# Kernel tuning notes

Measured on AMD Instinct MI355X. Metric: run time of the kernel, lower is better.

## Reference

```python
"""One inference step of a hybrid streaming encoder layer stack (DEPTH layers).

Each layer uses parallel head groups (Hymba-style) with sandwich RMSNorm:
  hn = RMSNorm(x); z = hn @ w_in  (one combined projection, columns split into
  [rglru gate | rglru input | gmlp u | gmlp v]);
  mixer A: causal depthwise conv (width 4) + RG-LRU over 8 block-diagonal heads, * gelu(gate);
  mixer B: gMLP spatial gating over 4 head groups, chunks of 128 positions, chunk-causal
           (64-frame blocks) masked 128x128 position-mixing matrix per head group;
  per-group output RMSNorm, concat, single output projection w_o, post-RMSNorm, residual add;
  channel mixer: up-projection -> causal depthwise conv (width 3) -> GeGLU -> down-projection,
  pre/post RMSNorm, residual add.

Inputs:
  x_prompt       (BATCH, SEQ, D_MODEL)       first SEQ frames of new streams (positions 0..SEQ-1)
  x_sample       (DEC_BATCH, DEC_SEQ, D_MODEL) next frames of running streams (positions PAST_LEN..)
  state_lru_h    (DEPTH, DEC_BATCH, D_A)     RG-LRU hidden state after PAST_LEN frames
  state_lru_conv (DEPTH, DEC_BATCH, 3, D_A)  last 3 pre-conv RG-LRU input rows
  state_ffn_conv (DEPTH, DEC_BATCH, 2, 2*D_FF) last 2 up-projected FFN rows
  weights with a leading DEPTH axis.
Outputs (tuple):
  y_prompt              (BATCH, SEQ, D_MODEL)
  y_sample              (DEC_BATCH, DEC_SEQ, D_MODEL)
  new_lru_h_prompt      (DEPTH, BATCH, D_A)
  new_lru_conv_prompt   (DEPTH, BATCH, 3, D_A)
  new_ffn_conv_prompt   (DEPTH, BATCH, 2, 2*D_FF)
  new_lru_h_sample      (DEPTH, DEC_BATCH, D_A)
  new_lru_conv_sample   (DEPTH, DEC_BATCH, 3, D_A)
  new_ffn_conv_sample   (DEPTH, DEC_BATCH, 2, 2*D_FF)
  new_gmlp_v_sample     (DEPTH, DEC_BATCH, DEC_SEQ, D_B)  normalised v rows of the new 128-chunk
"""
import jax, jax.numpy as jnp
from jax import lax

D_MODEL = 1024
BATCH = 8
SEQ = 2048
DEPTH = 1
DEC_BATCH = 16
DEC_SEQ = 64

CHUNK = 64
D_MIX = D_MODEL
D_A = D_MIX // 2
D_B = D_MIX - D_A
A_HEADS = 8
A_HEAD_DIM = D_A // A_HEADS
B_HEADS = 4
B_HEAD_DIM = D_B // B_HEADS
GMLP_CHUNK = 128
LRU_CONV = 4
LRU_C = 8.0
D_FF = 3 * D_MODEL
FFN_CONV = 3
D_IN = 2 * D_A + 2 * D_B
EPS = 1e-6


def rmsnorm(x, g):
    xf = x.astype(jnp.float32)
    y = xf * lax.rsqrt(jnp.mean(xf * xf, axis=-1, keepdims=True) + EPS) * g.astype(jnp.float32)
    return y.astype(x.dtype)


def layernorm(x, g, b):
    xf = x.astype(jnp.float32)
    mu = jnp.mean(xf, axis=-1, keepdims=True)
    var = jnp.mean(jnp.square(xf - mu), axis=-1, keepdims=True)
    y = (xf - mu) * lax.rsqrt(var + EPS) * g.astype(jnp.float32) + b.astype(jnp.float32)
    return y.astype(x.dtype)


def causal_dwconv(x, prev, w, b):
    """x (B,T,C), prev (B,K-1,C) earlier rows, w (K,C), b (C). Returns y and new last K-1 rows."""
    k = w.shape[0]
    t = x.shape[1]
    xp = jnp.concatenate([prev.astype(x.dtype), x], axis=1)
    y = b
    for j in range(k):
        y = y + xp[:, j:j + t] * w[j]
    return y.astype(x.dtype), xp[:, xp.shape[1] - (k - 1):]


def rg_lru(x, h0, w_r, b_r, w_i, b_i, lam, reset_first):
    """x (B,T,D_A) conv output, h0 (B,D_A). Per-token linear recurrence via associative scan."""
    bsz, t, _ = x.shape
    xf = x.astype(jnp.float32)
    xh = xf.reshape(bsz, t, A_HEADS, A_HEAD_DIM)
    r = jax.nn.sigmoid(jnp.einsum('bthd,hde->bthe', xh, w_r.astype(jnp.float32)).reshape(bsz, t, D_A) + b_r)
    i = jax.nn.sigmoid(jnp.einsum('bthd,hde->bthe', xh, w_i.astype(jnp.float32)).reshape(bsz, t, D_A) + b_i)
    log_a = -LRU_C * r * jax.nn.softplus(-lam.astype(jnp.float32))
    a = jnp.exp(log_a)
    mult = jnp.sqrt(-jnp.expm1(2.0 * log_a))
    if reset_first:
        mult = mult.at[:, 0].set(1.0)
    bterm = mult * (i * xf)
    bterm = bterm.at[:, 0].add(a[:, 0] * h0.astype(jnp.float32))

    def combine(c1, c2):
        a1, b1 = c1
        a2, b2 = c2
        return a1 * a2, a2 * b1 + b2

    _, h = lax.associative_scan(combine, (a, bterm), axis=1)
    return h.astype(x.dtype), h[:, -1].astype(x.dtype)


def spatial_gate(u, vn, w_s, b_s):
    """u, vn (B,T,D_B); T starts at a 128-chunk boundary; T multiple of 128 or T < 128."""
    bsz, t, _ = vn.shape
    l = min(t, GMLP_CHUNK)
    n = t // l
    vh = vn.reshape(bsz, n, l, B_HEADS, B_HEAD_DIM)
    blk = jnp.arange(l) // CHUNK
    mask = blk[:, None] >= blk[None, :]
    w = jnp.where(mask[None], w_s[:, :l, :l], 0.0)
    s = jnp.einsum('hij,bcjhd->bcihd', w, vh) + b_s[:, :l].T[None, None, :, :, None]
    return (u * s.reshape(bsz, t, D_B)).astype(u.dtype)


def layer(x, h0, conv_prev, ffn_prev, reset_first,
          g_pre1, w_in, w_conv_a, b_conv_a, w_r, b_r, w_i, b_i, lam, g_out_a,
          g_v, b_v, w_s, b_s, g_out_b, w_o, g_post1,
          g_pre2, w_up, w_conv_f, b_conv_f, w_down, g_post2):
    hn = rmsnorm(x, g_pre1)
    z = hn @ w_in
    gate_a = z[..., :D_A]
    xa = z[..., D_A:2 * D_A]
    u = z[..., 2 * D_A:2 * D_A + D_B]
    v = z[..., 2 * D_A + D_B:]
    xa_c, new_conv = causal_dwconv(xa, conv_prev, w_conv_a, b_conv_a)
    h, h_last = rg_lru(xa_c, h0, w_r, b_r, w_i, b_i, lam, reset_first)
    ya = rmsnorm(h * jax.nn.gelu(gate_a), g_out_a)
    vn = layernorm(v, g_v, b_v)
    yb = rmsnorm(spatial_gate(u, vn, w_s, b_s), g_out_b)
    mix = jnp.concatenate([ya, yb], axis=-1) @ w_o
    x = x + rmsnorm(mix, g_post1)
    hn2 = rmsnorm(x, g_pre2)
    up = hn2 @ w_up
    upc, new_ffn = causal_dwconv(up, ffn_prev, w_conv_f, b_conv_f)
    f = (jax.nn.gelu(upc[..., :D_FF]) * upc[..., D_FF:]) @ w_down
    x = x + rmsnorm(f, g_post2)
    return x, h_last, new_conv, new_ffn, vn


def setup_inputs(seed: int = 0) -> dict:
    key = jax.random.key(seed)
    ks = iter(jax.random.split(key, 40))
    nrm = lambda shape, s: jax.random.normal(next(ks), shape, jnp.float32) * s
    gain = lambda shape: 1.0 + nrm(shape, 0.05)
    a_base = jax.random.uniform(next(ks), (DEPTH, D_A), jnp.float32, 0.9, 0.999)
    a_root = a_base ** (1.0 / LRU_C)
    lam = jnp.log(a_root) - jnp.log1p(-a_root)
    return {
        "x_prompt": nrm((BATCH, SEQ, D_MODEL), 1.0),
        "x_sample": nrm((DEC_BATCH, DEC_SEQ, D_MODEL), 1.0),
        "state_lru_h": nrm((DEPTH, DEC_BATCH, D_A), 0.5),
        "state_lru_conv": nrm((DEPTH, DEC_BATCH, LRU_CONV - 1, D_A), 1.0),
        "state_ffn_conv": nrm((DEPTH, DEC_BATCH, FFN_CONV - 1, 2 * D_FF), 1.0),
        "g_pre1": gain((DEPTH, D_MODEL)),
        "w_in": nrm((DEPTH, D_MODEL, D_IN), D_MODEL ** -0.5),
        "w_conv_a": nrm((DEPTH, LRU_CONV, D_A), LRU_CONV ** -0.5),
        "b_conv_a": nrm((DEPTH, D_A), 0.02),
        "w_r": nrm((DEPTH, A_HEADS, A_HEAD_DIM, A_HEAD_DIM), A_HEAD_DIM ** -0.5),
        "b_r": nrm((DEPTH, D_A), 0.02),
        "w_i": nrm((DEPTH, A_HEADS, A_HEAD_DIM, A_HEAD_DIM), A_HEAD_DIM ** -0.5),
        "b_i": nrm((DEPTH, D_A), 0.02),
        "lam": lam,
        "g_out_a": gain((DEPTH, D_A)),
        "g_v": gain((DEPTH, D_B)),
        "b_v": nrm((DEPTH, D_B), 0.02),
        "w_s": nrm((DEPTH, B_HEADS, GMLP_CHUNK, GMLP_CHUNK), GMLP_CHUNK ** -0.5),
        "b_s": gain((DEPTH, B_HEADS, GMLP_CHUNK)),
        "g_out_b": gain((DEPTH, D_B)),
        "w_o": nrm((DEPTH, D_MIX, D_MODEL), D_MIX ** -0.5),
        "g_post1": gain((DEPTH, D_MODEL)),
        "g_pre2": gain((DEPTH, D_MODEL)),
        "w_up": nrm((DEPTH, D_MODEL, 2 * D_FF), D_MODEL ** -0.5),
        "w_conv_f": nrm((DEPTH, FFN_CONV, 2 * D_FF), FFN_CONV ** -0.5),
        "b_conv_f": nrm((DEPTH, 2 * D_FF), 0.02),
        "w_down": nrm((DEPTH, D_FF, D_MODEL), D_FF ** -0.5),
        "g_post2": gain((DEPTH, D_MODEL)),
    }


def reference(x_prompt, x_sample, state_lru_h, state_lru_conv, state_ffn_conv,
              g_pre1, w_in, w_conv_a, b_conv_a, w_r, b_r, w_i, b_i, lam, g_out_a,
              g_v, b_v, w_s, b_s, g_out_b, w_o, g_post1,
              g_pre2, w_up, w_conv_f, b_conv_f, w_down, g_post2):
    bp = x_prompt.shape[0]
    xp, xs = x_prompt, x_sample
    hp_l, cp_l, fp_l, hs_l, cs_l, fs_l, vs_l = [], [], [], [], [], [], []
    for l in range(DEPTH):
        w = (g_pre1[l], w_in[l], w_conv_a[l], b_conv_a[l], w_r[l], b_r[l], w_i[l], b_i[l], lam[l],
             g_out_a[l], g_v[l], b_v[l], w_s[l], b_s[l], g_out_b[l], w_o[l], g_post1[l],
             g_pre2[l], w_up[l], w_conv_f[l], b_conv_f[l], w_down[l], g_post2[l])
        h0_p = jnp.zeros((bp, D_A), xp.dtype)
        conv0_p = jnp.zeros((bp, LRU_CONV - 1, D_A), xp.dtype)
        ffn0_p = jnp.zeros((bp, FFN_CONV - 1, 2 * D_FF), xp.dtype)
        xp, hp, cp, fp, _ = layer(xp, h0_p, conv0_p, ffn0_p, True, *w)
        xs, hs, cs, fs, vs = layer(xs, state_lru_h[l], state_lru_conv[l], state_ffn_conv[l], False, *w)
        hp_l.append(hp); cp_l.append(cp); fp_l.append(fp)
        hs_l.append(hs); cs_l.append(cs); fs_l.append(fs); vs_l.append(vs)
    return (xp, xs,
            jnp.stack(hp_l), jnp.stack(cp_l), jnp.stack(fp_l),
            jnp.stack(hs_l), jnp.stack(cs_l), jnp.stack(fs_l), jnp.stack(vs_l))
```

## Files before the change

### kernel.hip

```cpp
#include <hip/hip_runtime.h>
#include <cstdio>
#include <cstdint>
namespace pg8 {
#define PG8_LAS __attribute__((address_space(3)))
typedef unsigned short bf16_t;
typedef short bf16x8 __attribute__((ext_vector_type(8)));
typedef float f32x4 __attribute__((ext_vector_type(4)));
typedef unsigned u32x4 __attribute__((ext_vector_type(4)));
constexpr int BM = 256, BK = 64, HALF = 128, HTB = HALF * BK * 2  , STAGE_BYTES = 8 * HTB, NXCD = 8, WGM = 8;

__host__ __device__ __forceinline__ int lds_byte(int r, int c) { const int st = (r >> 4) * 2 + (c >> 5), rr = r & 15, cc = c & 31, ob = rr * 64 + cc * 2; return st * 1024 + (ob ^ (((ob >> 9) & 1) << 5)); }
__host__ __device__ __forceinline__ void stage_rc(int b, int& R, int& C) { const int st = b / 1024, sb = b % 1024, swz = sb ^ (((sb >> 9) & 1) << 5); R = (st >> 1) * 16 + swz / 64; C = (st & 1) * 32 + (swz % 64) / 2; }
__host__ __device__ __forceinline__ int perm32(int rho) { const int n = rho >> 4, i = rho & 15; return 8 * (i >> 2) + 4 * n + (i & 3); }

struct Unit { int pm, pn, k0, ks, nt; };
struct Gemm { const bf16_t* A; const bf16_t* Bt; int M, N, K, ld; };

struct StaticOrder {
    int nM, nN, nwg, G, c, nt;
    __host__ __device__ void init(int M, int N, int Kc, int G_, int c_) { nM = M / BM; nN = N / BM; nwg = nM * nN; G = G_; c = c_; nt = Kc / BK; }
    __host__ __device__ bool next(int i, Unit& u) const {
        const long L = (long)i * G + c; if (L >= nwg) return false;
        int wgid = (int)L; { const int q = nwg / NXCD, r = nwg % NXCD, xcd = wgid % NXCD, off = wgid / NXCD; wgid = (xcd < r ? xcd * (q + 1) : r * (q + 1) + (xcd - r) * q) + off; }
        const int nig = WGM * nN, gid = wgid / nig, fm = gid * WGM, gsz = (nM - fm) < WGM ? (nM - fm) : WGM;
// ... 260 lines not shown
#pragma unroll
        for (int a = 0; a < 2; ++a)
#pragma unroll
            for (int b = 0; b < 2; ++b)
#pragma unroll
                for (int m = 0; m < 4; ++m)
#pragma unroll
                    for (int n = 0; n < 2; ++n) acc[a][b][m][n] = (f32x4){0.f, 0.f, 0.f, 0.f};
        cur = nxt; cA = nA; cB = nB; ++ui;
        if constexpr (ALIGN_EPI) { if (wr == 1) PG8_BAR; }
    }
    PG8_WAIT_V(0);
    if constexpr (!ALIGN_EPI) { if (wr == 0) PG8_BAR; }
    PG8_BAR;
    if constexpr (Epi::AFTER_DRAIN) { E.fused(acc, cur, wr, wc, fr, fq, lds, wid, lane); S.done(cur); }
#undef PG8_SA
#undef PG8_SB
#undef PG8_STAGE
#undef PG8_LDA
#undef PG8_LDB
#undef PG8_MMA
#undef PG8_WAIT_V
#undef PG8_WAIT_L
#undef PG8_BAR
#undef PG8_SCHED
}
}

constexpr int D = 1024, NB = 8, SEQ = 2048, NS = 16, SSEQ = 64, MP = NB * SEQ, M = MP + NS * SSEQ;
constexpr int DA = 512, DB = 512, DIN = 2048, FF = 3072, FF2 = 6144;
constexpr float EPS = 1e-6f;
constexpr size_t O_Y = 0, O_HP = (size_t)M * D, O_CP = O_HP + NB * DA, O_FP = O_CP + NB * 3 * DA, O_HS = O_FP + NB * 2 * FF2, O_CS = O_HS + NS * DA, O_FS = O_CS + NS * 3 * DA, O_VS = O_FS + NS * 2 * FF2,
                 O_END = O_VS + (size_t)NS * SSEQ * DB;
constexpr size_t MiB = 1u << 20;
constexpr size_t WS_CTL = 0, CTL_ZERO_BYTES = 65536;
constexpr size_t WS_WIN = 2 * MiB, WS_WO = 6 * MiB, WS_WUP = 8 * MiB, WS_WDN = 20 * MiB, WS_XN = 26 * MiB, WS_Z = 60 * MiB, WS_MIX = 128 * MiB, WS_HB = 60 * MiB, WS_F = 162 * MiB,
                 WS_XNB = 230 * MiB, WS_UB = 231 * MiB, WS_AGG = 237 * MiB, WS_WRF = 238 * MiB, WS_WSF = 238 * MiB + 262144  , WS_END = 239 * MiB,
                 WS_ZP = 162 * MiB  , WS_YP = 162 * MiB  ,
                 WS_FP = 26 * MiB  , WS_UBP = 162 * MiB  ;
constexpr int LDS_BYTES = 147456;

#define GAS __attribute__((address_space(1)))
#define LAS __attribute__((address_space(3)))
typedef unsigned short bf16;
typedef float f32x4 __attribute__((ext_vector_type(4)));
typedef short bf16x8 __attribute__((ext_vector_type(8)));
typedef unsigned v4u __attribute__((ext_vector_type(4)));
typedef unsigned v2u __attribute__((ext_vector_type(2)));
#define LDS_WAIT() asm volatile("s_waitcnt lgkmcnt(0)" ::: "memory")

__device__ __forceinline__ unsigned f2bf(float f) { unsigned u = __builtin_bit_cast(unsigned, f); return (u + 0x7fffu + ((u >> 16) & 1u)) >> 16; }
__device__ __forceinline__ unsigned pk2(float lo, float hi) { return f2bf(lo) | (f2bf(hi) << 16); }
__device__ __forceinline__ float bf2f(bf16 b) { return __builtin_bit_cast(float, (unsigned)b << 16); }
__device__ __forceinline__ float wave_sum(float v) {
#pragma unroll
    for (int o = 1; o < 64; o <<= 1) v += __shfl_xor(v, o);
    return v;
}
__device__ __forceinline__ float sigmoidf_(float z) { return __builtin_amdgcn_rcpf(1.0f + __builtin_amdgcn_exp2f(-1.4426950408889634f * z)); }

__device__ __forceinline__ void p0_transpose_item(const float* W, int K, int N, bf16* WT, bool up_perm, LAS float* scr, int item, int lane) {
    const int nblk = N / 32, kb = item / nblk, nb = item % nblk, k0 = 64 * kb, n0 = 32 * nb;
#pragma unroll
    for (int i = 0; i < 32; ++i) { const int kk = 2 * i + (lane >> 5); scr[kk * 33 + (lane & 31)] = W[(size_t)(k0 + kk) * N + n0 + (lane & 31)]; }
    LDS_WAIT(); asm volatile("" ::: "memory");
    int rb = n0; if (up_perm) { const int hi = n0 >= FF ? 1 : 0, cc = n0 - hi * FF; rb = (cc >> 7) * 256 + hi * 128 + (cc & 127); }
    const int c = lane & 7;
#pragma unroll
    for (int j = 0; j < 4; ++j) { const int n = (lane >> 3) + 8 * j; const LAS float* s = scr + (8 * c) * 33 + n;
        v4u o; o.x = pk2(s[0 * 33], s[1 * 33]); o.y = pk2(s[2 * 33], s[3 * 33]); o.z = pk2(s[4 * 33], s[5 * 33]); o.w = pk2(s[6 * 33], s[7 * 33]);
        *(v4u*)(WT + (size_t)(rb + n) * K + k0 + 8 * c) = o; }
    LDS_WAIT(); asm volatile("" ::: "memory");
}

struct P {
    const float *xp, *xs, *st_h, *st_conv, *st_ffn, *g_pre1, *w_in, *w_conv_a, *b_conv_a, *w_r, *b_r, *w_i, *b_i, *lam, *g_out_a, *g_v, *b_v, *w_s, *b_s, *g_out_b, *w_o, *g_post1, *g_pre2, *w_up,
                *w_conv_f, *b_conv_f, *w_down, *g_post2;
    float* out; unsigned char* ws;
};
__device__ __forceinline__ const float* xrow(const P& p, int m) { return m < MP ? p.xp + (size_t)m * D : p.xs + (size_t)(m - MP) * D; }

template <int R> __device__ __forceinline__ void wave_sum_n(float (&v)[R]) {
#pragma unroll
    for (int o = 1; o < 64; o <<= 1) {
#pragma unroll
        for (int r = 0; r < R; ++r) v[r] += __shfl_xor(v[r], o); }
}
__device__ __forceinline__ float sumsq4(const f32x4 v) { return (v.x * v.x + v.y * v.y) + (v.z * v.z + v.w * v.w); }
__device__ __forceinline__ unsigned long long pk4(const f32x4 v) { return (unsigned long long)pk2(v.x, v.y) | ((unsigned long long)pk2(v.z, v.w) << 32); }
template <int R> __device__ __forceinline__ void rows_pre1(const P& p, int m0, int lane) {
    const f32x4* gr = (const f32x4*)p.g_pre1 + lane;
    f32x4 v[R][4]; float s[R];
#pragma unroll
    for (int r = 0; r < R; ++r) { const f32x4* xr = (const f32x4*)xrow(p, m0 + r) + lane;
#pragma unroll
        for (int j = 0; j < 4; ++j) v[r][j] = xr[64 * j]; }
#pragma unroll
    for (int r = 0; r < R; ++r) { s[r] = 0.f;
#pragma unroll
        for (int j = 0; j < 4; ++j) s[r] += sumsq4(v[r][j]); }
    wave_sum_n<R>(s);
    f32x4 g[4];
#pragma unroll
    for (int j = 0; j < 4; ++j) g[j] = gr[64 * j];
#pragma unroll
    for (int r = 0; r < R; ++r) { const float rs = 1.0f / sqrtf(s[r] * (1.f / D) + EPS);
        unsigned long long* o8 = (unsigned long long*)((bf16*)(p.ws + WS_XN) + (size_t)(m0 + r) * D) + lane;
#pragma unroll
        for (int j = 0; j < 4; ++j) o8[64 * j] = pk4(v[r][j] * rs * g[j]); }
}
template <int R> __device__ __forceinline__ void rows_post1(const P& p, int m0, int lane) {
    const f32x4* g1 = (const f32x4*)p.g_post1 + lane; const f32x4* g2 = (const f32x4*)p.g_pre2 + lane;
    f32x4 y[R][4], x[R][4]; float s[R];
#pragma unroll
    for (int r = 0; r < R; ++r) { const int m = m0 + r; const f32x4* xr = (const f32x4*)xrow(p, m) + lane; const f32x4* yr = (const f32x4*)(p.out + O_Y + (size_t)m * D) + lane;
#pragma unroll
        for (int j = 0; j < 4; ++j) { x[r][j] = xr[64 * j];
            if (m < MP) y[r][j] = yr[64 * j];
            else { const f32x4* yp = (const f32x4*)((const float*)(p.ws + WS_YP) + (size_t)(m - MP) * D) + lane + 64 * j; y[r][j] = (yp[0] + yp[262144]) + (yp[2 * 262144] + yp[3 * 262144]); } } }
#pragma unroll
    for (int r = 0; r < R; ++r) { s[r] = 0.f;
#pragma unroll
        for (int j = 0; j < 4; ++j) s[r] += sumsq4(y[r][j]); }
    wave_sum_n<R>(s);
    f32x4 gg[4];
#pragma unroll
    for (int j = 0; j < 4; ++j) gg[j] = g1[64 * j];
    float s2[R];
#pragma unroll
    for (int r = 0; r < R; ++r) { const float rs = 1.0f / sqrtf(s[r] * (1.f / D) + EPS); f32x4* yr = (f32x4*)(p.out + O_Y + (size_t)(m0 + r) * D) + lane; s2[r] = 0.f;
#pragma unroll
        for (int j = 0; j < 4; ++j) { y[r][j] = x[r][j] + y[r][j] * rs * gg[j]; yr[64 * j] = y[r][j]; s2[r] += sumsq4(y[r][j]); } }
    wave_sum_n<R>(s2);
#pragma unroll
    for (int j = 0; j < 4; ++j) gg[j] = g2[64 * j];
#pragma unroll
    for (int r = 0; r < R; ++r) { const int m = m0 + r; const float rs2 = 1.0f / sqrtf(s2[r] * (1.f / D) + EPS);
        unsigned long long* o8 = (unsigned long long*)((bf16*)(p.ws + WS_XN) + (size_t)m * D) + lane;
        unsigned long long* b8 = nullptr;
// ... 66 lines not shown
    for (int sc = 0; sc < 4; ++sc) {
        float xc[16];
#pragma unroll
        for (int tt = 0; tt < 16; ++tt) { const float xin = bf2f(xr[tt]);
            const float v = cb + cw0 * xm3 + cw1 * xm2 + cw2 * xm1 + cw3 * xin; xm3 = xm2; xm2 = xm1; xm1 = xin; xc[tt] = v; XC[tt * 72 + lane] = (bf16)f2bf(v); }
        float gt[16];
#pragma unroll
        for (int tt = 0; tt < 16; ++tt) gt[tt] = bf2f(gr[tt]);
        if (sc < 3) { const bf16* zn = Z + (size_t)(row0 + (sc + 1) * 16) * DIN + c;
#pragma unroll
            for (int tt = 0; tt < 16; ++tt) { xr[tt] = zn[(size_t)tt * DIN + DA]; if (FINAL) gr[tt] = zn[(size_t)tt * DIN]; } }
        LDS_WAIT();
        const bf16x8 a0 = *(const LAS bf16x8*)(XC + (lane & 15) * 72 + (lane >> 4) * 8), a1 = *(const LAS bf16x8*)(XC + (lane & 15) * 72 + 32 + (lane >> 4) * 8);
#pragma unroll
        for (int nt = 0; nt < 4; ++nt) { pg8::f32x4 ar = {0.f, 0.f, 0.f, 0.f}, ai = {0.f, 0.f, 0.f, 0.f};
            const bf16x8 br0 = wfrag[nt * 64], br1 = wfrag[(4 + nt) * 64], bi0 = wfrag[(size_t)8 * 8 * 64 + nt * 64], bi1 = wfrag[(size_t)8 * 8 * 64 + (4 + nt) * 64];
            ar = __builtin_amdgcn_mfma_f32_16x16x32_bf16(a0, br0, ar, 0, 0, 0); ar = __builtin_amdgcn_mfma_f32_16x16x32_bf16(a1, br1, ar, 0, 0, 0);
            ai = __builtin_amdgcn_mfma_f32_16x16x32_bf16(a0, bi0, ai, 0, 0, 0); ai = __builtin_amdgcn_mfma_f32_16x16x32_bf16(a1, bi1, ai, 0, 0, 0);
#pragma unroll
            for (int r = 0; r < 4; ++r) { RB[((lane >> 4) * 4 + r) * 64 + nt * 16 + (lane & 15)] = ar[r]; IB[((lane >> 4) * 4 + r) * 64 + nt * 16 + (lane & 15)] = ai[r]; } }
        LDS_WAIT();
        if (FINAL && sc > 0) __syncthreads();
#pragma unroll
        for (int tt = 0; tt < 16; ++tt) {
            const float rg = sigmoidf_(RB[tt * 64 + lane] + br), ig = sigmoidf_(IB[tt * 64 + lane] + bi);
            const float la = m8sp * rg; const float a = __builtin_amdgcn_exp2f(1.4426950408889634f * la);
            const float x2 = la + la; const float ser = -x2 * (1.0f + x2 * (0.5f + x2 * (0.16666667f + x2 * (0.041666668f + x2 * 0.0083333338f))));
            const float om = x2 > -0.25f ? ser : 1.0f - a * a;
            float mult = __builtin_amdgcn_sqrtf(om); if (first && sc == 0 && tt == 0) mult = 1.0f;
            h = a * h + mult * (ig * xc[tt]); slog += la;
            if (FINAL) YS[tt * DA + c] = h * pg8::gelu_tanh(gt[tt]);
        }
        LDS_WAIT();
        if (FINAL) {
            __syncthreads();
#pragma unroll
            for (int tj = 0; tj < 2; ++tj) { const int t = wave * 2 + tj;
                const f32x4 va = *(const LAS f32x4*)(YS + t * DA + lane * 8), vb = *(const LAS f32x4*)(YS + t * DA + lane * 8 + 4);
                const float ss = wave_sum((va.x * va.x + va.y * va.y) + (va.z * va.z + va.w * va.w) + (vb.x * vb.x + vb.y * vb.y) + (vb.z * vb.z + vb.w * vb.w));
                const float rs = 1.0f / sqrtf(ss * (1.f / DA) + EPS);
                v4u o; o.x = pk2(va.x * rs * ga.x, va.y * rs * ga.y); o.y = pk2(va.z * rs * ga.z, va.w * rs * ga.w); o.z = pk2(vb.x * rs * gb.x, vb.y * rs * gb.y); o.w = pk2(vb.z * rs * gb.z, vb.w * rs * gb.w);
                *(v4u*)(MIX + (size_t)(row0 + sc * 16 + t) * D + lane * 8) = o; }
            LDS_WAIT();
        }
    }
    if (!FINAL) { AGG[(size_t)q * 2 * DA + c] = expf(slog); AGG[(size_t)q * 2 * DA + DA + c] = h; return; }
    if (smp || cc == 31) {
        float* oh = smp ? p.out + O_HS + (size_t)sidx * DA : p.out + O_HP + (size_t)b * DA; oh[c] = h;
        float* oc = smp ? p.out + O_CS + (size_t)sidx * 3 * DA : p.out + O_CP + (size_t)b * 3 * DA; oc[c] = xm3; oc[DA + c] = xm2; oc[2 * DA + c] = xm1;
    }
    __syncthreads();
}

constexpr int VP = 132;
constexpr int MB_GOB = 512 * VP * 2;
__device__ __forceinline__ void mixer_b_item(const P& p, LAS unsigned char* lds, int k, int wave, int lane) {
    asm volatile("" : "+v"(lane));
    const bool smp = k >= 128; const int sidx = k - 128; const int L = smp ? 64 : 128; const int row0 = smp ? MP + sidx * SSEQ : k * 128;
    const bf16* Z = (const bf16*)(p.ws + WS_Z);
    LAS bf16* VNt = (LAS bf16*)lds;
    LAS float* GOB = (LAS float*)(lds + MB_GOB);
    GOB[threadIdx.x] = p.g_out_b[threadIdx.x];
    const int RW = L / 8;
    {
    float gv[8], bv[8];
#pragma unroll
    for (int e = 0; e < 8; ++e) { gv[e] = p.g_v[e * 64 + lane]; bv[e] = p.b_v[e * 64 + lane]; }
#pragma unroll 1
    for (int jj = 0; jj < RW; jj += 4) { const int j0 = wave * RW + jj;
        float v[4][8]; float s[4];
#pragma unroll
        for (int r = 0; r < 4; ++r) { const bf16* zr = Z + (size_t)(row0 + j0 + r) * DIN + 3 * DA;
#pragma unroll
            for (int e = 0; e < 8; ++e) v[r][e] = bf2f(zr[e * 64 + lane]); }
#pragma unroll
        for (int r = 0; r < 4; ++r) { s[r] = 0.f;
#pragma unroll
            for (int e = 0; e < 8; ++e) s[r] += v[r][e]; }
        wave_sum_n<4>(s);
        float s2[4];
#pragma unroll
        for (int r = 0; r < 4; ++r) { const float mu = s[r] * (1.f / DB); s2[r] = 0.f;
#pragma unroll
            for (int e = 0; e < 8; ++e) { v[r][e] -= mu; s2[r] += v[r][e] * v[r][e]; } }
        wave_sum_n<4>(s2);
#pragma unroll
        for (int r = 0; r < 4; ++r) { const float rstd = 1.0f / sqrtf(s2[r] * (1.f / DB) + EPS); const int j = j0 + r;
#pragma unroll
            for (int e = 0; e < 8; ++e) { const float vn = v[r][e] * rstd * gv[e] + bv[e]; VNt[(e * 64 + lane) * VP + j] = (bf16)f2bf(vn);
                if (smp) p.out[O_VS + ((size_t)sidx * SSEQ + j) * DB + e * 64 + lane] = vn; } }
    }
    }
    __syncthreads();
    if (wave * 16 < L) {
        const int i0 = wave * 16, nks = (smp || i0 < 64) ? 2 : 4;
        int il = lane & 15, kg = lane >> 4; asm volatile("" : "+v"(il), "+v"(kg));
        const int row = row0 + i0 + il;
        bf16* MIX = (bf16*)(p.ws + WS_MIX);
        bf16x8 wf[2][4]; v2u uraw[4][8]; float bsv[4];
        const bf16x8* wsf = (const bf16x8*)(p.ws + WS_WSF) + (size_t)wave * 4 * 64 + lane;
#pragma unroll
        for (int hh = 0; hh < 4; ++hh) { bsv[hh] = p.b_s[hh * 128 + i0 + il];
#pragma unroll
            for (int dt = 0; dt < 8; ++dt) uraw[hh][dt] = *(const v2u*)(Z + (size_t)row * DIN + 2 * DA + hh * 128 + dt * 16 + kg * 4);
        }
#pragma unroll
        for (int ks = 0; ks < 4; ++ks) wf[0][ks] = wsf[ks * 64];
        float ss = 0.f, rs = 0.f;
#pragma unroll 1
        for (int pass = 0; pass < 2; ++pass) {
            bf16* mrow = MIX + (size_t)row * D + DA + kg * 4; unsigned gobo = (unsigned)(MB_GOB + kg * 16);
            asm volatile("" : "+v"(mrow), "+v"(gobo));
#pragma unroll
            for (int hh = 0; hh < 4; ++hh) {
#pragma unroll
                for (int ks = 0; ks < 4; ++ks) wf[(hh + 1) & 1][ks] = wsf[(size_t)(((hh + 1) & 3) * 8 * 4 + ks) * 64];
                unsigned vbase = (unsigned)(((hh * 128 + il) * VP + kg * 8) * 2);
                asm volatile("" : "+v"(vbase));
#pragma unroll
                for (int dt = 0; dt < 8; ++dt) { pg8::f32x4 a = {0.f, 0.f, 0.f, 0.f};
#pragma unroll
                    for (int ks = 0; ks < 4; ++ks) if (ks < nks) { const LAS bf16* vp = (const LAS bf16*)(lds + vbase) + (dt * 16) * VP + ks * 32;
                        typedef short s16x4 __attribute__((ext_vector_type(4)));
                        const s16x4 lo = *(const LAS s16x4*)vp, hi = *(const LAS s16x4*)(vp + 4);
                        const bf16x8 af = {lo[0], lo[1], lo[2], lo[3], hi[0], hi[1], hi[2], hi[3]};
                        a = __builtin_amdgcn_mfma_f32_16x16x32_bf16(af, wf[hh & 1][ks], a, 0, 0, 0); }
                    const v2u ur = uraw[hh][dt];
                    const pg8::f32x4 u4 = {__builtin_bit_cast(float, ur.x << 16), __builtin_bit_cast(float, ur.x & 0xffff0000u), __builtin_bit_cast(float, ur.y << 16), __builtin_bit_cast(float, ur.y & 0xffff0000u)};
                    const pg8::f32x4 yv = u4 * (a + bsv[hh]);
                    if (pass == 0) ss += (yv[0] * yv[0] + yv[1] * yv[1]) + (yv[2] * yv[2] + yv[3] * yv[3]);
                    else { const f32x4 g = *(const LAS f32x4*)(lds + gobo + (hh * 128 + dt * 16) * 4);
                        v2u o; o.x = pk2(yv[0] * rs * g.x, yv[1] * rs * g.y); o.y = pk2(yv[2] * rs * g.z, yv[3] * rs * g.w);
                        *(v2u*)(mrow + hh * 128 + dt * 16) = o; }
                    __builtin_amdgcn_sched_barrier(0);
                }
            }
            if (pass == 0) { ss += __shfl_xor(ss, 16); ss += __shfl_xor(ss, 32); rs = 1.0f / sqrtf(ss * (1.f / DB) + EPS); }
        }
    }
    __syncthreads();
}

#define XB_TMO      128
#define XB_XCNT(j)  (256  + 64 * (j))
#define XB_XSUB(j)  (1280 + 64 * (j))
#define XB_XGEN(j)  (2304 + 64 * (j))
#define XB_TOP      3328
#define XB_TOPGEN   3392
#define XCD_BAR_WORDS 3456
#define XB_SPIN_CAP (1u << 18)

__device__ __forceinline__ unsigned xb_ld(unsigned* p)              { return __hip_atomic_load(p, __ATOMIC_RELAXED, __HIP_MEMORY_SCOPE_AGENT); }
__device__ __forceinline__ unsigned xb_add(unsigned* p, unsigned v) { return __hip_atomic_fetch_add(p, v, __ATOMIC_RELAXED, __HIP_MEMORY_SCOPE_AGENT); }
__device__ __forceinline__ unsigned xb_xcc_id() { return (unsigned)__builtin_amdgcn_s_getreg((3 << 11) | 20) & 0xFu; }
#define XB_SPIN(cond, bar) do { unsigned _sp = 0; while (cond) { __builtin_amdgcn_s_sleep(1); \
    if ((++_sp & 255u) == 0u) { if (xb_ld(&(bar)[XB_TMO])) break; if (_sp > XB_SPIN_CAP) { atomicAdd(&(bar)[XB_TMO], 1u); break; } } } } while (0)

struct XcdBarrier {
    unsigned* bar; unsigned x;
    volatile LAS unsigned* st;
};

__device__ __forceinline__ XcdBarrier xcd_barrier_post(unsigned* bar, volatile LAS unsigned* st) {
    XcdBarrier b; b.bar = bar; b.x = xb_xcc_id(); b.st = st;
    if (threadIdx.x == 0) (void)xb_add(&bar[XB_XCNT(b.x)], 1u);
    return b;
}
__device__ __forceinline__ void xcd_barrier_complete(unsigned* bar, unsigned x, unsigned& nloc, unsigned& nx) {
    const unsigned G = gridDim.x * gridDim.y * gridDim.z;
    unsigned sum, cnt, mine, sp = 0u;
    for (;;) {
        sum = 0u; cnt = 0u; mine = 0u;
#pragma unroll
        for (unsigned j = 0; j < 16; ++j) { const unsigned c = xb_ld(&bar[XB_XCNT(j)]); sum += c; cnt += (c > 0u) ? 1u : 0u; mine = (j == x) ? c : mine; }
        if (sum == G) break;
        __builtin_amdgcn_s_sleep(1);
        if ((++sp & 255u) == 0u) { if (xb_ld(&bar[XB_TMO])) break; if (sp > XB_SPIN_CAP) { atomicAdd(&bar[XB_TMO], 1u); break; } }
    }
    nloc = mine > 0u ? mine : 1u; nx = cnt > 0u ? cnt : 1u;
}

__device__ __forceinline__ void xcd_barrier(const XcdBarrier& b) {
    asm volatile("s_waitcnt vmcnt(0)" ::: "memory");
    __syncthreads();
    if (threadIdx.x == 0) {
        unsigned* bar = b.bar;
        __builtin_amdgcn_s_waitcnt(0);
        unsigned nloc = b.st[0], nx = b.st[1];
        if (nloc == 0u) { xcd_barrier_complete(bar, b.x, nloc, nx); b.st[0] = nloc; b.st[1] = nx; }
        const unsigned old = xb_add(&bar[XB_XSUB(b.x)], 1u);
// ... 26 lines not shown
    const int G = gridDim.x, bx = blockIdx.x;
    const int gw = bx * 8 + wave, NGW = G * 8;
    P p;
    p.xp = args.in[0]; p.xs = args.in[1]; p.st_h = args.in[2]; p.st_conv = args.in[3]; p.st_ffn = args.in[4]; p.g_pre1 = args.in[5]; p.w_in = args.in[6]; p.w_conv_a = args.in[7]; p.b_conv_a = args.in[8];
    p.w_r = args.in[9]; p.b_r = args.in[10]; p.w_i = args.in[11]; p.b_i = args.in[12]; p.lam = args.in[13]; p.g_out_a = args.in[14]; p.g_v = args.in[15]; p.b_v = args.in[16]; p.w_s = args.in[17]; p.b_s = args.in[18];
    p.g_out_b = args.in[19]; p.w_o = args.in[20]; p.g_post1 = args.in[21]; p.g_pre2 = args.in[22]; p.w_up = args.in[23]; p.w_conv_f = args.in[24]; p.b_conv_f = args.in[25]; p.w_down = args.in[26]; p.g_post2 = args.in[27];
    p.out = args.out; p.ws = args.ws;
    unsigned char* ws = args.ws;
    bf16 *Wt_in = (bf16*)(ws + WS_WIN), *Wt_o = (bf16*)(ws + WS_WO), *Wt_up = (bf16*)(ws + WS_WUP), *Wt_dn = (bf16*)(ws + WS_WDN);
    bf16 *XN = (bf16*)(ws + WS_XN), *Zb = (bf16*)(ws + WS_Z), *MIX = (bf16*)(ws + WS_MIX), *HB = (bf16*)(ws + WS_HB), *XNB = (bf16*)(ws + WS_XNB), *UB = (bf16*)(ws + WS_UB);
    float* Fb = (float*)(ws + WS_F);
    const int lo = args.ph_lo, hi = args.ph_hi;
    volatile LAS unsigned* MISC = (volatile LAS unsigned*)(lds + LDS_BYTES - 64);
    if (tid < 16) MISC[tid] = 0u;
    __syncthreads();
    XcdBarrier bar = xcd_barrier_post((unsigned*)(ws + WS_CTL) + 1024, MISC);
#ifndef PHASE_MASK
#define PHASE_MASK 0x3ff
#endif
#define IN(k) ((((PHASE_MASK) >> (k)) & 1) && lo <= (k) && (k) < hi)
#ifndef SYNC_REPS
#define SYNC_REPS 1
#endif
#ifndef MIX_REPS
#define MIX_REPS 1
#endif
#ifndef REP_MASK
#define REP_MASK 0
#endif
#define PHASE(k) for (int r_ = 0; r_ < ((((REP_MASK) >> (k)) & 1) ? 2 : 1); ++r_) if (r_ && (xcd_barrier(bar), false)) {} else if (IN(k))
#define SEAM(k) do { if (IN(k) && IN((k) + 1)) { for (int r_ = 0; r_ < SYNC_REPS; ++r_) xcd_barrier(bar); } } while (0)

    PHASE(0) {
        LAS float* scr = (LAS float*)(lds + wave * 16384);
        constexpr int I_IN = (D / 64) * (DIN / 32), I_O = (D / 64) * (D / 32), I_UP = (D / 64) * (FF2 / 32), I_DN = (FF / 64) * (D / 32);
        for (int it = gw; it < I_IN + I_O + I_UP + I_DN; it += NGW) { int r = it;
            if (r < I_IN) { p0_transpose_item(p.w_in, D, DIN, Wt_in, false, scr, r, lane); continue; } r -= I_IN;
            if (r < I_O) { p0_transpose_item(p.w_o, D, D, Wt_o, false, scr, r, lane); continue; } r -= I_O;
            if (r < I_UP) { p0_transpose_item(p.w_up, D, FF2, Wt_up, true, scr, r, lane); continue; } r -= I_UP;
            p0_transpose_item(p.w_down, FF, D, Wt_dn, false, scr, r, lane); }
        for (int idx = bx * 512 + tid; idx < 2 * 8 * 8 * 64 * 8; idx += G * 512) { const int j = idx & 7, ln = (idx >> 3) & 63, f = (idx >> 9) & 7, hh = (idx >> 12) & 7, mat = idx >> 15;
            const int d = (f >> 2) * 32 + (ln >> 4) * 8 + j, e = (f & 3) * 16 + (ln & 15);
            ((bf16*)(ws + WS_WRF))[idx] = (bf16)f2bf((mat ? p.w_i : p.w_r)[(size_t)hh * 4096 + d * 64 + e]); }
        for (int idx = bx * 512 + tid; idx < 4 * 8 * 4 * 64 * 8; idx += G * 512) { const int j = idx & 7, ln = (idx >> 3) & 63, ks = (idx >> 9) & 3, it = (idx >> 11) & 7, hh = idx >> 14;
            ((bf16*)(ws + WS_WSF))[idx] = (bf16)f2bf(p.w_s[((size_t)hh * 128 + it * 16 + (ln & 15)) * 128 + ks * 32 + (ln >> 4) * 8 + j]); }
        for (int m0 = gw * 2; m0 < M; m0 += NGW * 2) rows_pre1<2>(p, m0, lane);
        __syncthreads();
    }
    SEAM(0);
    PHASE(1) { pg8::Gemm g{XN, Wt_in, M, DIN, D, D}; pg8::ComboOrder S; S.init(MP, DIN, D, G, bx, 64, 4, 4);
        pg8::EpiZ E{Zb, DIN, (float*)(ws + WS_ZP), (size_t)1024 * DIN};
        pg8::gemm_phase<pg8::EpiZ, pg8::ComboOrder, true, true>(lds, g, S, E); }
    SEAM(1);
    for (int rep_ = 0; rep_ < MIX_REPS; ++rep_) {
    PHASE(2) {
        for (int idx = bx * 512 + tid; idx < 1024 * (DIN / 8); idx += G * 512) {
            const f32x4* zp = (const f32x4*)(ws + WS_ZP) + (size_t)idx * 2; constexpr size_t SS = (size_t)1024 * DIN / 4;
            const f32x4 a = (zp[0] + zp[SS]) + (zp[2 * SS] + zp[3 * SS]), b2 = (zp[1] + zp[SS + 1]) + (zp[2 * SS + 1] + zp[3 * SS + 1]);
            v4u o; o.x = pk2(a.x, a.y); o.y = pk2(a.z, a.w); o.z = pk2(b2.x, b2.y); o.w = pk2(b2.z, b2.w);
            *((v4u*)(Zb + (size_t)MP * DIN) + idx) = o; }
        for (int it = bx; it < NB * 31; it += G) { const int q = (it / 31) * 32 + it % 31; mixer_a_item<false>(p, lds, q, wave, lane); } }
    SEAM(2);
    PHASE(3) { for (int it = bx; it < 272 + 144; it += G) { if (it < 272) mixer_a_item<true>(p, lds, it, wave, lane); else mixer_b_item(p, lds, it - 272, wave, lane); } }
    SEAM(3);
    }
    PHASE(4) { pg8::Gemm g{MIX, Wt_o, M, D, D, D}; pg8::ComboOrder S; S.init(MP, D, D, G, bx, 64, 4, 4);
        pg8::EpiF32 E{p.out + O_Y, D, nullptr, 64, (float*)(ws + WS_YP), (size_t)1024 * D};
        pg8::gemm_phase<pg8::EpiF32, pg8::ComboOrder, true, true>(lds, g, S, E); }
    SEAM(4);
    PHASE(5) { for (int m0 = gw * 2; m0 < M; m0 += NGW * 2) rows_post1<2>(p, m0, lane); }
    SEAM(5);
    PHASE(6) { pg8::Gemm g{XNB, Wt_up, 512, FF2, D, D}; pg8::StaticOrder S; S.init(512, FF2, D, G, bx);
        pg8::EpiBf16<0> E{UB, FF2, nullptr, 0, 0, 1.f};
        pg8::gemm_phase<pg8::EpiBf16<0>, pg8::StaticOrder, true, true>(lds, g, S, E); }
    SEAM(6);
    PHASE(7) { pg8::Gemm g{XN, Wt_up, M, FF2, D, D}; pg8::StaticOrder S; S.init(M, FF2, D, G, bx);
        pg8::EpiConvGeglu E{HB, UB, p.st_ffn, p.w_conv_f, p.b_conv_f, p.out + O_FP, p.out + O_FS};
        pg8::gemm_phase<pg8::EpiConvGeglu, pg8::StaticOrder, true, true>(lds, g, S, E); }
    SEAM(7);
    PHASE(8) { pg8::Gemm g{HB, Wt_dn, M, D, FF, FF}; pg8::ComboOrder S; S.init(MP, D, FF, G, bx, 64, 4, 8);
        pg8::EpiF32 E{Fb, D, nullptr, 64, (float*)(ws + WS_FP), (size_t)1024 * D};
        pg8::gemm_phase<pg8::EpiF32, pg8::ComboOrder, true, true>(lds, g, S, E); }
    SEAM(8);
    PHASE(9) { for (int m0 = gw * 2; m0 < M; m0 += NGW * 2) rows_post2<2>(p, m0, lane); }
#undef IN
#undef SEAM
}

extern "C" void kernel_launch(void* const* d_in, const int* in_sizes, int n_in, void* d_out, int out_size, void* d_ws, size_t ws_size, hipStream_t stream) {
    static int grid = 0;
    if (grid == 0) {
        if (n_in != 28 || (size_t)out_size != O_END || ws_size < WS_END) { fprintf(stderr, "kernel_launch: unexpected shapes: n_in %d out %d ws %zu\n", n_in, out_size, ws_size); grid = -1; return; }
        int dev = 0, cus = 0, per_cu = 0;
        if (hipGetDevice(&dev) != hipSuccess || hipDeviceGetAttribute(&cus, hipDeviceAttributeMultiprocessorCount, dev) != hipSuccess) { grid = -1; return; }
        if (hipFuncSetAttribute((const void*)fwd, hipFuncAttributeMaxDynamicSharedMemorySize, LDS_BYTES) != hipSuccess) { fprintf(stderr, "kernel_launch: hipFuncSetAttribute failed\n"); grid = -1; return; }
        if (hipOccupancyMaxActiveBlocksPerMultiprocessor(&per_cu, (const void*)fwd, 512, LDS_BYTES) != hipSuccess || per_cu < 1) { fprintf(stderr, "kernel_launch: occupancy query failed (%d)\n", per_cu); (void)hipGetLastError(); per_cu = 1; }
        grid = cus * 1;
        if (grid > 256) grid = 256;
    }
    if (grid < 0) return;
    if (hipMemsetAsync((char*)d_ws + WS_CTL, 0, CTL_ZERO_BYTES, stream) != hipSuccess) { fprintf(stderr, "kernel_launch: memset failed\n"); return; }
    Args a{};
    for (int i = 0; i < 28; ++i) a.in[i] = (const float*)d_in[i];
    a.out = (float*)d_out; a.ws = (unsigned char*)d_ws; a.ph_lo = 0; a.ph_hi = NPH;
    void* kargs[] = {&a};
    const hipError_t e = hipLaunchCooperativeKernel((const void*)fwd, dim3(grid), dim3(512), kargs, LDS_BYTES, stream);
    if (e != hipSuccess) fprintf(stderr, "kernel_launch: cooperative launch failed: %s (grid %d)\n", hipGetErrorString(e), grid);
}
```

Baseline: 764.4 us.

## Keep RG-LRU chunk coefficients in registers across phases and restructure gMLP LDS layout

```diff
diff --git a/kernel.hip b/kernel.hip
--- a/kernel.hip
+++ b/kernel.hip
@@ -336,10 +336,12 @@
 __device__ __forceinline__ unsigned f2bf(float f) { unsigned u = __builtin_bit_cast(unsigned, f); return (u + 0x7fffu + ((u >> 16) & 1u)) >> 16; }
 __device__ __forceinline__ unsigned pk2(float lo, float hi) { return f2bf(lo) | (f2bf(hi) << 16); }
 __device__ __forceinline__ float bf2f(bf16 b) { return __builtin_bit_cast(float, (unsigned)b << 16); }
+template <int CTRL> __device__ __forceinline__ float dppf(float v) { return __builtin_bit_cast(float, __builtin_amdgcn_update_dpp(0, __builtin_bit_cast(int, v), CTRL, 0xf, 0xf, true)); }
 __device__ __forceinline__ float wave_sum(float v) {
-#pragma unroll
-    for (int o = 1; o < 64; o <<= 1) v += __shfl_xor(v, o);
-    return v;
+    v += dppf<0xB1>(v); v += dppf<0x4E>(v); v += dppf<0x141>(v); v += dppf<0x140>(v);
+    const float r0 = __builtin_bit_cast(float, __builtin_amdgcn_readlane(__builtin_bit_cast(int, v), 0)), r1 = __builtin_bit_cast(float, __builtin_amdgcn_readlane(__builtin_bit_cast(int, v), 16));
+    const float r2 = __builtin_bit_cast(float, __builtin_amdgcn_readlane(__builtin_bit_cast(int, v), 32)), r3 = __builtin_bit_cast(float, __builtin_amdgcn_readlane(__builtin_bit_cast(int, v), 48));
+    return (r0 + r1) + (r2 + r3);
 }
 __device__ __forceinline__ float sigmoidf_(float z) { return __builtin_amdgcn_rcpf(1.0f + __builtin_amdgcn_exp2f(-1.4426950408889634f * z)); }
 
@@ -366,9 +368,7 @@
 
 template <int R> __device__ __forceinline__ void wave_sum_n(float (&v)[R]) {
 #pragma unroll
-    for (int o = 1; o < 64; o <<= 1) {
-#pragma unroll
-        for (int r = 0; r < R; ++r) v[r] += __shfl_xor(v[r], o); }
+    for (int r = 0; r < R; ++r) v[r] = wave_sum(v[r]);
 }
 __device__ __forceinline__ float sumsq4(const f32x4 v) { return (v.x * v.x + v.y * v.y) + (v.z * v.z + v.w * v.w); }
 __device__ __forceinline__ unsigned long long pk4(const f32x4 v) { return (unsigned long long)pk2(v.x, v.y) | ((unsigned long long)pk2(v.z, v.w) << 32); }
@@ -541,43 +541,144 @@
     __syncthreads();
 }
 
-constexpr int VP = 132;
-constexpr int MB_GOB = 512 * VP * 2;
+template <int DUMMY>
+__device__ __forceinline__ void mixer_a_pass1(const P& p, LAS unsigned char* lds, int q, int wave, int lane, float (&A)[64], float (&B)[64], float& xm3, float& xm2, float& xm1) {
+    asm volatile("" : "+v"(lane));
+    const int b = q >> 5, cc = q & 31; const int row0 = b * SEQ + cc * 64; const int c = wave * 64 + lane;
+    const bf16* Z = (const bf16*)(p.ws + WS_Z); float* AGG = (float*)(p.ws + WS_AGG);
+    LAS unsigned char* wl = lds + wave * MA_WL;
+    LAS bf16* XC = (LAS bf16*)wl; LAS float* RB = (LAS float*)(wl + 2560); LAS float* IB = (LAS float*)(wl + 2560 + 4096);
+    const bf16x8* wfrag = (const bf16x8*)(p.ws + WS_WRF) + (size_t)wave * 8 * 64 + lane;
+    const float cw0 = p.w_conv_a[c], cw1 = p.w_conv_a[DA + c], cw2 = p.w_conv_a[2 * DA + c], cw3 = p.w_conv_a[3 * DA + c], cb = p.b_conv_a[c];
+    const float br = p.b_r[c], bi = p.b_i[c];
+    const float m8sp = -8.0f * log1pf(expf(-p.lam[c]));
+    if (cc == 0) { xm3 = xm2 = xm1 = 0.f; }
+    else { const bf16* zp = Z + (size_t)(row0 - 3) * DIN + DA + c; xm3 = bf2f(zp[0]); xm2 = bf2f(zp[DIN]); xm1 = bf2f(zp[2 * DIN]); }
+    float h = 0.f, slog = 0.f;
+    unsigned short xr[16];
+    { const bf16* zr0 = Z + (size_t)row0 * DIN + DA + c;
+#pragma unroll
+      for (int tt = 0; tt < 16; ++tt) xr[tt] = zr0[(size_t)tt * DIN]; }
+#pragma unroll
+    for (int sc = 0; sc < 4; ++sc) {
+        float xc[16];
+#pragma unroll
+        for (int tt = 0; tt < 16; ++tt) { const float xin = bf2f(xr[tt]);
+            const float v = cb + cw0 * xm3 + cw1 * xm2 + cw2 * xm1 + cw3 * xin; xm3 = xm2; xm2 = xm1; xm1 = xin; xc[tt] = v; XC[tt * 72 + lane] = (bf16)f2bf(v); }
+        if (sc < 3) { const bf16* zn = Z + (size_t)(row0 + (sc + 1) * 16) * DIN + DA + c;
+#pragma unroll
+            for (int tt = 0; tt < 16; ++tt) xr[tt] = zn[(size_t)tt * DIN]; }
+        LDS_WAIT();
+        const bf16x8 a0 = *(const LAS bf16x8*)(XC + (lane & 15) * 72 + (lane >> 4) * 8), a1 = *(const LAS bf16x8*)(XC + (lane & 15) * 72 + 32 + (lane >> 4) * 8);
+#pragma unroll
+        for (int nt = 0; nt < 4; ++nt) { pg8::f32x4 ar = {0.f, 0.f, 0.f, 0.f}, ai = {0.f, 0.f, 0.f, 0.f};
+            const bf16x8 br0 = wfrag[nt * 64], br1 = wfrag[(4 + nt) * 64], bi0 = wfrag[(size_t)8 * 8 * 64 + nt * 64], bi1 = wfrag[(size_t)8 * 8 * 64 + (4 + nt) * 64];
+            ar = __builtin_amdgcn_mfma_f32_16x16x32_bf16(a0, br0, ar, 0, 0, 0); ar = __builtin_amdgcn_mfma_f32_16x16x32_bf16(a1, br1, ar, 0, 0, 0);
+            ai = __builtin_amdgcn_mfma_f32_16x16x32_bf16(a0, bi0, ai, 0, 0, 0); ai = __builtin_amdgcn_mfma_f32_16x16x32_bf16(a1, bi1, ai, 0, 0, 0);
+#pragma unroll
+            for (int r = 0; r < 4; ++r) { RB[((lane >> 4) * 4 + r) * 64 + nt * 16 + (lane & 15)] = ar[r]; IB[((lane >> 4) * 4 + r) * 64 + nt * 16 + (lane & 15)] = ai[r]; } }
+        LDS_WAIT();
+#pragma unroll
+        for (int tt = 0; tt < 16; ++tt) {
+            const float rg = sigmoidf_(RB[tt * 64 + lane] + br), ig = sigmoidf_(IB[tt * 64 + lane] + bi);
+            const float la = m8sp * rg; const float a = __builtin_amdgcn_exp2f(1.4426950408889634f * la);
+            const float x2 = la + la; const float ser = -x2 * (1.0f + x2 * (0.5f + x2 * (0.16666667f + x2 * (0.041666668f + x2 * 0.0083333338f))));
+            const float om = x2 > -0.25f ? ser : 1.0f - a * a;
+            float mult = __builtin_amdgcn_sqrtf(om); if (cc == 0 && sc == 0 && tt == 0) mult = 1.0f;
+            const float bt = mult * (ig * xc[tt]);
+            A[sc * 16 + tt] = a; B[sc * 16 + tt] = bt; h = a * h + bt; slog += la;
+        }
+        LDS_WAIT();
+        __builtin_amdgcn_sched_barrier(0);
+    }
+    AGG[(size_t)q * 2 * DA + c] = expf(slog); AGG[(size_t)q * 2 * DA + DA + c] = h;
+}
+template <int DUMMY>
+__device__ __forceinline__ void mixer_a_pass2(const P& p, LAS unsigned char* lds, int q, int wave, int lane, const float (&A)[64], const float (&B)[64], float xm3, float xm2, float xm1) {
+    asm volatile("" : "+v"(lane));
+    const int b = q >> 5, cc = q & 31; const int row0 = b * SEQ + cc * 64; const int c = wave * 64 + lane;
+    const bf16* Z = (const bf16*)(p.ws + WS_Z); const float* AGG = (const float*)(p.ws + WS_AGG);
+    LAS float* YS = (LAS float*)(lds + MA_YS);
+    bf16* MIX = (bf16*)(p.ws + WS_MIX);
+    unsigned short gr[16];
+    { const bf16* zr0 = Z + (size_t)row0 * DIN + c;
+#pragma unroll
+      for (int tt = 0; tt < 16; ++tt) gr[tt] = zr0[(size_t)tt * DIN]; }
+    float h = 0.f;
+    { const float* ag = AGG + (size_t)(b * 32) * 2 * DA + c;
+#pragma unroll 1
+      for (int k0 = 0; k0 < cc; k0 += 16) { float Pk[16], Hk[16];
+#pragma unroll
+          for (int j = 0; j < 16; ++j) { const int kk = (k0 + j < cc) ? k0 + j : 0; Pk[j] = ag[(size_t)kk * 2 * DA]; Hk[j] = ag[(size_t)kk * 2 * DA + DA]; }
+#pragma unroll
+          for (int j = 0; j < 16; ++j) if (k0 + j < cc) h = Pk[j] * h + Hk[j]; } }
+    const f32x4 ga = *(const f32x4*)(p.g_out_a + lane * 8), gb = *(const f32x4*)(p.g_out_a + lane * 8 + 4);
+#pragma unroll
+    for (int sc = 0; sc < 4; ++sc) {
+        float gt[16];
+#pragma unroll
+        for (int tt = 0; tt < 16; ++tt) gt[tt] = bf2f(gr[tt]);
+        if (sc < 3) { const bf16* zn = Z + (size_t)(row0 + (sc + 1) * 16) * DIN + c;
+#pragma unroll
+            for (int tt = 0; tt < 16; ++tt) gr[tt] = zn[(size_t)tt * DIN]; }
+        if (sc > 0) __syncthreads();
+#pragma unroll
+        for (int tt = 0; tt < 16; ++tt) { h = A[sc * 16 + tt] * h + B[sc * 16 + tt]; YS[tt * DA + c] = h * pg8::gelu_tanh(gt[tt]); }
+        LDS_WAIT();
+        __syncthreads();
+#pragma unroll
+        for (int tj = 0; tj < 2; ++tj) { const int t = wave * 2 + tj;
+            const f32x4 va = *(const LAS f32x4*)(YS + t * DA + lane * 8), vb = *(const LAS f32x4*)(YS + t * DA + lane * 8 + 4);
+            const float ss = wave_sum((va.x * va.x + va.y * va.y) + (va.z * va.z + va.w * va.w) + (vb.x * vb.x + vb.y * vb.y) + (vb.z * vb.z + vb.w * vb.w));
+            const float rs = 1.0f / sqrtf(ss * (1.f / DA) + EPS);
+            v4u o; o.x = pk2(va.x * rs * ga.x, va.y * rs * ga.y); o.y = pk2(va.z * rs * ga.z, va.w * rs * ga.w); o.z = pk2(vb.x * rs * gb.x, vb.y * rs * gb.y); o.w = pk2(vb.z * rs * gb.z, vb.w * rs * gb.w);
+            *(v4u*)(MIX + (size_t)(row0 + sc * 16 + t) * D + lane * 8) = o; }
+        LDS_WAIT();
+        __builtin_amdgcn_sched_barrier(0);
+    }
+    if (cc == 31) { p.out[O_HP + (size_t)b * DA + c] = h; float* oc = p.out + O_CP + (size_t)b * 3 * DA; oc[c] = xm3; oc[DA + c] = xm2; oc[2 * DA + c] = xm1; }
+    __syncthreads();
+}
+
+#ifndef B1_REPS
+#define B1_REPS 1
+#endif
+#ifndef B2_REPS
+#define B2_REPS 1
+#endif
+constexpr int VNP = 528;
+constexpr int MB_GOB = 128 * VNP * 2;
 __device__ __forceinline__ void mixer_b_item(const P& p, LAS unsigned char* lds, int k, int wave, int lane) {
     asm volatile("" : "+v"(lane));
     const bool smp = k >= 128; const int sidx = k - 128; const int L = smp ? 64 : 128; const int row0 = smp ? MP + sidx * SSEQ : k * 128;
     const bf16* Z = (const bf16*)(p.ws + WS_Z);
-    LAS bf16* VNt = (LAS bf16*)lds;
+    LAS bf16* VN = (LAS bf16*)lds;
     LAS float* GOB = (LAS float*)(lds + MB_GOB);
     GOB[threadIdx.x] = p.g_out_b[threadIdx.x];
     const int RW = L / 8;
     {
-    float gv[8], bv[8];
-#pragma unroll
-    for (int e = 0; e < 8; ++e) { gv[e] = p.g_v[e * 64 + lane]; bv[e] = p.b_v[e * 64 + lane]; }
+    const f32x4 gv0 = *(const f32x4*)(p.g_v + lane * 8), gv1 = *(const f32x4*)(p.g_v + lane * 8 + 4), bv0 = *(const f32x4*)(p.b_v + lane * 8), bv1 = *(const f32x4*)(p.b_v + lane * 8 + 4);
+#pragma unroll 1
+    for (int b1_ = 0; b1_ < B1_REPS; ++b1_)
 #pragma unroll 1
     for (int jj = 0; jj < RW; jj += 4) { const int j0 = wave * RW + jj;
-        float v[4][8]; float s[4];
-#pragma unroll
-        for (int r = 0; r < 4; ++r) { const bf16* zr = Z + (size_t)(row0 + j0 + r) * DIN + 3 * DA;
-#pragma unroll
-            for (int e = 0; e < 8; ++e) v[r][e] = bf2f(zr[e * 64 + lane]); }
-#pragma unroll
-        for (int r = 0; r < 4; ++r) { s[r] = 0.f;
-#pragma unroll
-            for (int e = 0; e < 8; ++e) s[r] += v[r][e]; }
+        f32x4 va[4], vb[4]; float s[4];
+#pragma unroll
+        for (int r = 0; r < 4; ++r) { const v4u raw = *(const v4u*)(Z + (size_t)(row0 + j0 + r) * DIN + 3 * DA + lane * 8);
+            va[r] = (f32x4){__builtin_bit_cast(float, raw.x << 16), __builtin_bit_cast(float, raw.x & 0xffff0000u), __builtin_bit_cast(float, raw.y << 16), __builtin_bit_cast(float, raw.y & 0xffff0000u)};
+            vb[r] = (f32x4){__builtin_bit_cast(float, raw.z << 16), __builtin_bit_cast(float, raw.z & 0xffff0000u), __builtin_bit_cast(float, raw.w << 16), __builtin_bit_cast(float, raw.w & 0xffff0000u)};
+            s[r] = ((va[r].x + va[r].y) + (va[r].z + va[r].w)) + ((vb[r].x + vb[r].y) + (vb[r].z + vb[r].w)); }
         wave_sum_n<4>(s);
         float s2[4];
 #pragma unroll
-        for (int r = 0; r < 4; ++r) { const float mu = s[r] * (1.f / DB); s2[r] = 0.f;
-#pragma unroll
-            for (int e = 0; e < 8; ++e) { v[r][e] -= mu; s2[r] += v[r][e] * v[r][e]; } }
+        for (int r = 0; r < 4; ++r) { const float mu = s[r] * (1.f / DB); va[r] = va[r] - mu; vb[r] = vb[r] - mu; s2[r] = sumsq4(va[r]) + sumsq4(vb[r]); }
         wave_sum_n<4>(s2);
 #pragma unroll
         for (int r = 0; r < 4; ++r) { const float rstd = 1.0f / sqrtf(s2[r] * (1.f / DB) + EPS); const int j = j0 + r;
-#pragma unroll
-            for (int e = 0; e < 8; ++e) { const float vn = v[r][e] * rstd * gv[e] + bv[e]; VNt[(e * 64 + lane) * VP + j] = (bf16)f2bf(vn);
-                if (smp) p.out[O_VS + ((size_t)sidx * SSEQ + j) * DB + e * 64 + lane] = vn; } }
+            const f32x4 na = va[r] * rstd * gv0 + bv0, nb = vb[r] * rstd * gv1 + bv1;
+            v4u o; o.x = pk2(na.x, na.y); o.y = pk2(na.z, na.w); o.z = pk2(nb.x, nb.y); o.w = pk2(nb.z, nb.w);
+            *(LAS v4u*)(VN + j * VNP + lane * 8) = o;
+            if (smp) { float* ov = p.out + O_VS + ((size_t)sidx * SSEQ + j) * DB + lane * 8; *(f32x4*)ov = na; *(f32x4*)(ov + 4) = nb; } }
     }
     }
     __syncthreads();
@@ -597,34 +698,34 @@
         for (int ks = 0; ks < 4; ++ks) wf[0][ks] = wsf[ks * 64];
         float ss = 0.f, rs = 0.f;
 #pragma unroll 1
-        for (int pass = 0; pass < 2; ++pass) {
+        for (int pass = 0; pass < 2 * B2_REPS; ++pass) {
             bf16* mrow = MIX + (size_t)row * D + DA + kg * 4; unsigned gobo = (unsigned)(MB_GOB + kg * 16);
             asm volatile("" : "+v"(mrow), "+v"(gobo));
 #pragma unroll
             for (int hh = 0; hh < 4; ++hh) {
 #pragma unroll
                 for (int ks = 0; ks < 4; ++ks) wf[(hh + 1) & 1][ks] = wsf[(size_t)(((hh + 1) & 3) * 8 * 4 + ks) * 64];
-                unsigned vbase = (unsigned)(((hh * 128 + il) * VP + kg * 8) * 2);
+                unsigned vbase = (unsigned)(((kg * 8 + (il >> 2)) * VNP + hh * 128 + 4 * (il & 3)) * 2);
                 asm volatile("" : "+v"(vbase));
 #pragma unroll
                 for (int dt = 0; dt < 8; ++dt) { pg8::f32x4 a = {0.f, 0.f, 0.f, 0.f};
 #pragma unroll
-                    for (int ks = 0; ks < 4; ++ks) if (ks < nks) { const LAS bf16* vp = (const LAS bf16*)(lds + vbase) + (dt * 16) * VP + ks * 32;
+                    for (int ks = 0; ks < 4; ++ks) if (ks < nks) { const LAS bf16* vp = (const LAS bf16*)(lds + vbase) + (ks * 32) * VNP + dt * 16;
                         typedef short s16x4 __attribute__((ext_vector_type(4)));
-                        const s16x4 lo = *(const LAS s16x4*)vp, hi = *(const LAS s16x4*)(vp + 4);
+                        const s16x4 lo = __builtin_amdgcn_ds_read_tr16_b64_v4i16((LAS s16x4*)vp), hi = __builtin_amdgcn_ds_read_tr16_b64_v4i16((LAS s16x4*)(vp + 4 * VNP));
                         const bf16x8 af = {lo[0], lo[1], lo[2], lo[3], hi[0], hi[1], hi[2], hi[3]};
                         a = __builtin_amdgcn_mfma_f32_16x16x32_bf16(af, wf[hh & 1][ks], a, 0, 0, 0); }
                     const v2u ur = uraw[hh][dt];
                     const pg8::f32x4 u4 = {__builtin_bit_cast(float, ur.x << 16), __builtin_bit_cast(float, ur.x & 0xffff0000u), __builtin_bit_cast(float, ur.y << 16), __builtin_bit_cast(float, ur.y & 0xffff0000u)};
                     const pg8::f32x4 yv = u4 * (a + bsv[hh]);
-                    if (pass == 0) ss += (yv[0] * yv[0] + yv[1] * yv[1]) + (yv[2] * yv[2] + yv[3] * yv[3]);
+                    if ((pass & 1) == 0) ss += (yv[0] * yv[0] + yv[1] * yv[1]) + (yv[2] * yv[2] + yv[3] * yv[3]);
                     else { const f32x4 g = *(const LAS f32x4*)(lds + gobo + (hh * 128 + dt * 16) * 4);
                         v2u o; o.x = pk2(yv[0] * rs * g.x, yv[1] * rs * g.y); o.y = pk2(yv[2] * rs * g.z, yv[3] * rs * g.w);
                         *(v2u*)(mrow + hh * 128 + dt * 16) = o; }
                     __builtin_amdgcn_sched_barrier(0);
                 }
             }
-            if (pass == 0) { ss += __shfl_xor(ss, 16); ss += __shfl_xor(ss, 32); rs = 1.0f / sqrtf(ss * (1.f / DB) + EPS); }
+            if ((pass & 1) == 0) { ss += __shfl_xor(ss, 16); ss += __shfl_xor(ss, 32); rs = 1.0f / sqrtf(ss * (1.f / DB) + EPS); ss = 0.f; }
         }
     }
     __syncthreads();
@@ -757,6 +858,7 @@
         pg8::EpiZ E{Zb, DIN, (float*)(ws + WS_ZP), (size_t)1024 * DIN};
         pg8::gemm_phase<pg8::EpiZ, pg8::ComboOrder, true, true>(lds, g, S, E); }
     SEAM(1);
+    float maA[64], maB[64], ma3 = 0.f, ma2 = 0.f, ma1 = 0.f;
     for (int rep_ = 0; rep_ < MIX_REPS; ++rep_) {
     PHASE(2) {
         for (int idx = bx * 512 + tid; idx < 1024 * (DIN / 8); idx += G * 512) {
@@ -764,9 +866,21 @@
             const f32x4 a = (zp[0] + zp[SS]) + (zp[2 * SS] + zp[3 * SS]), b2 = (zp[1] + zp[SS + 1]) + (zp[2 * SS + 1] + zp[3 * SS + 1]);
             v4u o; o.x = pk2(a.x, a.y); o.y = pk2(a.z, a.w); o.z = pk2(b2.x, b2.y); o.w = pk2(b2.z, b2.w);
             *((v4u*)(Zb + (size_t)MP * DIN) + idx) = o; }
-        for (int it = bx; it < NB * 31; it += G) { const int q = (it / 31) * 32 + it % 31; mixer_a_item<false>(p, lds, q, wave, lane); } }
+        if (G == 256) mixer_a_pass1<0>(p, lds, bx, wave, lane, maA, maB, ma3, ma2, ma1); }
     SEAM(2);
-    PHASE(3) { for (int it = bx; it < 272 + 144; it += G) { if (it < 272) mixer_a_item<true>(p, lds, it, wave, lane); else mixer_b_item(p, lds, it - 272, wave, lane); } }
+#ifndef PASS2_REPS
+#define PASS2_REPS 1
+#endif
+#ifndef R1_REPS
+#define R1_REPS 1
+#endif
+    PHASE(3) { for (int r2_ = 0; r2_ < PASS2_REPS; ++r2_) if (G == 256) mixer_a_pass2<0>(p, lds, bx, wave, lane, maA, maB, ma3, ma2, ma1);
+#ifndef R1A_REPS
+#define R1A_REPS 0
+#endif
+        for (int r1_ = 0; r1_ < R1A_REPS; ++r1_) if (bx < 16) mixer_a_item<true>(p, lds, 256 + bx, wave, lane);
+        for (int r1_ = 0; r1_ < R1_REPS; ++r1_)
+        for (int it = bx; it < 16 + 144; it += G) { if (it < 16) mixer_a_item<true>(p, lds, 256 + it, wave, lane); else mixer_b_item(p, lds, it - 16, wave, lane); } }
     SEAM(3);
     }
     PHASE(4) { pg8::Gemm g{MIX, Wt_o, M, D, D, D}; pg8::ComboOrder S; S.init(MP, D, D, G, bx, 64, 4, 4);
```

Result: faster. 725.2 us (-5.1%).
